# Optimization experiments

Hardware: AMD Instinct MI355X
Metric: run time of the kernel (lower is better)

## Reference

```python
import math
import jax, jax.numpy as jnp
from jax import lax

D_MODEL = 1024
BATCH = 4
SEQ = 4096
DEPTH = 2

CHUNK = 64
EPS = 1e-6
D_MIX = D_MODEL
CONV_K = 4

SSD_HEADS = 8
SSD_HEAD_DIM = 64
SSD_DIM = SSD_HEADS * SSD_HEAD_DIM
SSD_GROUPS = 2
SSD_STATE = 128
SSD_CONV_DIM = SSD_DIM + 2 * SSD_GROUPS * SSD_STATE

ATT_HEADS = 4
ATT_KV_HEADS = 2
ATT_HEAD_DIM = 64
ATT_DIM = ATT_HEADS * ATT_HEAD_DIM
ATT_KV_DIM = ATT_KV_HEADS * ATT_HEAD_DIM
WINDOW = 128
WIN_CHUNKS = WINDOW // CHUNK

GDN_HEADS = 4
GDN_HEAD_K = 64
GDN_HEAD_V = 64
GDN_KDIM = GDN_HEADS * GDN_HEAD_K
GDN_DIM = GDN_HEADS * GDN_HEAD_V
GDN_CONV_DIM = 2 * GDN_KDIM + GDN_DIM

FF = ((8 * D_MODEL // 3 + 255) // 256) * 256

IN_SIZES = (ATT_DIM, ATT_KV_DIM, ATT_KV_DIM,
            SSD_DIM, SSD_CONV_DIM, SSD_HEADS,
            GDN_CONV_DIM, GDN_DIM, GDN_HEADS, GDN_HEADS)
IN_COLS = sum(IN_SIZES)


def _offsets(sizes):
    out, acc = [], 0
    for s in sizes[:-1]:
        acc += s
        out.append(acc)
    return out


def rmsnorm(x, w):
    xf = x.astype(jnp.float32)
    y = xf * lax.rsqrt(jnp.mean(xf * xf, axis=-1, keepdims=True) + EPS)
    return (y * w.astype(jnp.float32)).astype(x.dtype)


def l2norm(x):
    return x * lax.rsqrt(jnp.sum(x * x, axis=-1, keepdims=True) + EPS)


def causal_dwconv(x, w, b=None):
    k = w.shape[0]
    t = x.shape[1]
    xp = jnp.pad(x, ((0, 0), (k - 1, 0), (0, 0)))
    y = xp[:, 0:t] * w[0]
    for i in range(1, k):
        y = y + xp[:, i:i + t] * w[i]
    if b is not None:
        y = y + b
    return y


def alibi_slopes(n):
    return 2.0 ** (-8.0 * jnp.arange(1, n + 1, dtype=jnp.float32) / n)


def lower_exp_diff(cs):
    n = cs.shape[-1]
    tril = jnp.tril(jnp.ones((n, n), dtype=bool))
    diff = cs[..., :, None] - cs[..., None, :]
    return jnp.where(tril, jnp.exp(jnp.where(tril, diff, 0.0)), 0.0)


def swa_sink_alibi(q, k, v, sinks):
    bsz, t = q.shape[0], q.shape[1]
    nc = t // CHUNK
    grp = ATT_HEADS // ATT_KV_HEADS
    band = (WIN_CHUNKS + 1) * CHUNK
    qc = q.reshape(bsz, nc, CHUNK, ATT_KV_HEADS, grp, ATT_HEAD_DIM)
    padw = ((0, 0), (WIN_CHUNKS * CHUNK, 0), (0, 0))
    kp = jnp.pad(k, padw).reshape(bsz, nc + WIN_CHUNKS, CHUNK, ATT_KV_HEADS, ATT_HEAD_DIM)
    vp = jnp.pad(v, padw).reshape(bsz, nc + WIN_CHUNKS, CHUNK, ATT_KV_HEADS, ATT_HEAD_DIM)
    kb = jnp.concatenate([kp[:, j:j + nc] for j in range(WIN_CHUNKS + 1)], axis=2)
    vb = jnp.concatenate([vp[:, j:j + nc] for j in range(WIN_CHUNKS + 1)], axis=2)
    s = jnp.einsum('bcikgd,bcjkd->bckgij', qc, kb).astype(jnp.float32) * (ATT_HEAD_DIM ** -0.5)
    qi = jnp.arange(CHUNK)[:, None]
    kj = jnp.arange(band)[None, :]
    dist = jnp.abs(qi + WIN_CHUNKS * CHUNK - kj).astype(jnp.float32)
    slopes = alibi_slopes(ATT_HEADS).reshape(ATT_KV_HEADS, grp)
    s = s - slopes[:, :, None, None] * dist
    key_chunk = jnp.arange(nc)[:, None] - WIN_CHUNKS + (jnp.arange(band) // CHUNK)[None, :]
    valid = key_chunk >= 0
    s = jnp.where(valid[None, :, None, None, None, :], s, -jnp.inf)
    sink = jnp.broadcast_to(sinks.astype(jnp.float32).reshape(1, 1, ATT_KV_HEADS, grp, 1, 1),
                            s.shape[:-1] + (1,))
    p = jax.nn.softmax(jnp.concatenate([s, sink], axis=-1), axis=-1)[..., :band]
    o = jnp.einsum('bckgij,bcjkd->bcikgd', p.astype(v.dtype), vb)
    return o.reshape(bsz, t, ATT_DIM)


def ssd_mixer(z, xbc, dt, conv_w, conv_b, dt_bias, a_log, d_skip, norm_w):
    bsz, t = xbc.shape[0], xbc.shape[1]
    nc = t // CHUNK
    hpg = SSD_HEADS // SSD_GROUPS
    xbc = jax.nn.silu(causal_dwconv(xbc, conv_w, conv_b)).astype(jnp.float32)
    xs, bm, cm = jnp.split(xbc, [SSD_DIM, SSD_DIM + SSD_GROUPS * SSD_STATE], axis=-1)
    xs = xs.reshape(bsz, t, SSD_HEADS, SSD_HEAD_DIM)
    bm = jnp.repeat(bm.reshape(bsz, t, SSD_GROUPS, SSD_STATE), hpg, axis=2)
    cm = jnp.repeat(cm.reshape(bsz, t, SSD_GROUPS, SSD_STATE), hpg, axis=2)
    dt = jax.nn.softplus(dt.astype(jnp.float32) + dt_bias.astype(jnp.float32))
    a = -jnp.exp(a_log.astype(jnp.float32))
    xc = (xs * dt[..., None]).reshape(bsz, nc, CHUNK, SSD_HEADS, SSD_HEAD_DIM)
    bc = bm.reshape(bsz, nc, CHUNK, SSD_HEADS, SSD_STATE)
    cc = cm.reshape(bsz, nc, CHUNK, SSD_HEADS, SSD_STATE)
    da = (dt * a).reshape(bsz, nc, CHUNK, SSD_HEADS).transpose(0, 3, 1, 2)
    a_cs = jnp.cumsum(da, axis=-1)
    lmat = lower_exp_diff(a_cs)
    scores = jnp.einsum('bclhn,bcshn->bhcls', cc, bc) * lmat
    y_diag = jnp.einsum('bhcls,bcshp->bclhp', scores, xc)
    decay_states = jnp.exp(a_cs[..., -1:] - a_cs)
    chunk_states = jnp.einsum('bclhn,bhcl,bclhp->bchpn', bc, decay_states, xc)
    chunk_decay = jnp.exp(a_cs[..., -1])

    def step(state, inp):
        new, dec = inp
        return state * dec[..., None, None] + new, state

    init = jnp.zeros((bsz, SSD_HEADS, SSD_HEAD_DIM, SSD_STATE), jnp.float32)
    _, prev = lax.scan(step, init, (chunk_states.transpose(1, 0, 2, 3, 4),
                                    chunk_decay.transpose(2, 0, 1)))
    prev = prev.transpose(1, 0, 2, 3, 4)
    y_off = jnp.einsum('bclhn,bchpn,bhcl->bclhp', cc, prev, jnp.exp(a_cs))
    y = (y_diag + y_off).reshape(bsz, t, SSD_HEADS, SSD_HEAD_DIM) + xs * d_skip.astype(jnp.float32)[:, None]
    g = y.reshape(bsz, t, SSD_DIM) * jax.nn.silu(z.astype(jnp.float32))
    g = g.reshape(bsz, t, SSD_GROUPS, SSD_DIM // SSD_GROUPS)
    g = g * lax.rsqrt(jnp.mean(g * g, axis=-1, keepdims=True) + EPS)
    return (g.reshape(bsz, t, SSD_DIM) * norm_w.astype(jnp.float32)).astype(z.dtype)


def gdn_mixer(qkv, z, b, a, conv_w, dt_bias, a_log, norm_w):
    bsz, t = qkv.shape[0], qkv.shape[1]
    nc = t // CHUNK
    qkv = jax.nn.silu(causal_dwconv(qkv, conv_w)).astype(jnp.float32)
    q, k, v = jnp.split(qkv, [GDN_KDIM, 2 * GDN_KDIM], axis=-1)
    q = l2norm(q.reshape(bsz, t, GDN_HEADS, GDN_HEAD_K)) * (GDN_HEAD_K ** -0.5)
    k = l2norm(k.reshape(bsz, t, GDN_HEADS, GDN_HEAD_K))
    v = v.reshape(bsz, t, GDN_HEADS, GDN_HEAD_V)
    beta = jax.nn.sigmoid(b.astype(jnp.float32))
    g = -jnp.exp(a_log.astype(jnp.float32)) * jax.nn.softplus(a.astype(jnp.float32) + dt_bias.astype(jnp.float32))

    def chunks(u):
        return u.reshape(bsz, nc, CHUNK, GDN_HEADS, u.shape[-1]).transpose(0, 3, 1, 2, 4)

    qc, kc, vc = chunks(q), chunks(k), chunks(v)
    betac = beta.reshape(bsz, nc, CHUNK, GDN_HEADS).transpose(0, 3, 1, 2)
    gc = jnp.cumsum(g.reshape(bsz, nc, CHUNK, GDN_HEADS).transpose(0, 3, 1, 2), axis=-1)
    decay = lower_exp_diff(gc)
    kbeta = kc * betac[..., None]
    strict = jnp.tril(jnp.einsum('bhcid,bhcjd->bhcij', kbeta, kc) * decay, -1)
    rhs = jnp.concatenate([vc * betac[..., None], kbeta * jnp.exp(gc)[..., None]], axis=-1)
    sol = lax.linalg.triangular_solve(strict, rhs, left_side=True, lower=True, unit_diagonal=True)
    u, w = jnp.split(sol, [GDN_HEAD_V], axis=-1)
    qk = jnp.einsum('bhcid,bhcjd->bhcij', qc, kc) * decay

    def step(state, inp):
        q_i, k_i, u_i, w_i, qk_i, g_i = inp
        v_new = u_i - jnp.einsum('bhld,bhde->bhle', w_i, state)
        o = (jnp.einsum('bhld,bhde->bhle', q_i * jnp.exp(g_i)[..., None], state)
             + jnp.einsum('bhls,bhse->bhle', qk_i, v_new))
        g_last = g_i[..., -1]
        state = (state * jnp.exp(g_last)[..., None, None]
                 + jnp.einsum('bhld,bhle->bhde', k_i * jnp.exp(g_last[..., None] - g_i)[..., None], v_new))
        return state, o

    xs = tuple(jnp.moveaxis(u_, 2, 0) for u_ in (qc, kc, u, w, qk, gc))
    init = jnp.zeros((bsz, GDN_HEADS, GDN_HEAD_K, GDN_HEAD_V), jnp.float32)
    _, o = lax.scan(step, init, xs)
    o = o.transpose(1, 0, 3, 2, 4).reshape(bsz, t, GDN_HEADS, GDN_HEAD_V)
    o = o * lax.rsqrt(jnp.mean(o * o, axis=-1, keepdims=True) + EPS) * norm_w.astype(jnp.float32)
    o = o * jax.nn.silu(z.astype(jnp.float32).reshape(bsz, t, GDN_HEADS, GDN_HEAD_V))
    return o.reshape(bsz, t, GDN_DIM).astype(z.dtype)


def setup_inputs(seed: int = 0) -> dict:
    key = jax.random.key(seed)
    ks = jax.random.split(key, 24)
    L = DEPTH

    def nrm(k, shape, scale):
        return jax.random.normal(k, shape, jnp.float32) * scale

    def gain(k, shape):
        return 1.0 + 0.05 * jax.random.normal(k, shape, jnp.float32)

    def dt_bias_init(k, shape):
        u = jax.random.uniform(k, shape, jnp.float32, math.log(1e-3), math.log(1e-1))
        dtv = jnp.exp(u)
        return dtv + jnp.log(-jnp.expm1(-dtv))

    def a_log_init(k, shape):
        return jnp.log(jax.random.uniform(k, shape, jnp.float32, 1.0, 16.0))

    return {
        "x": nrm(ks[0], (BATCH, SEQ, D_MODEL), 1.0),
        "pre_mix_norm": gain(ks[1], (L, D_MODEL)),
        "post_mix_norm": gain(ks[2], (L, D_MODEL)),
        "pre_ffn_norm": gain(ks[3], (L, D_MODEL)),
        "post_ffn_norm": gain(ks[4], (L, D_MODEL)),
        "w_in": nrm(ks[5], (L, D_MODEL, IN_COLS), D_MODEL ** -0.5),
        "w_out": nrm(ks[6], (L, D_MIX, D_MODEL), D_MIX ** -0.5),
        "attn_sinks": nrm(ks[7], (L, ATT_HEADS), 0.5),
        "ssd_conv_w": nrm(ks[8], (L, CONV_K, SSD_CONV_DIM), CONV_K ** -0.5),
        "ssd_conv_b": nrm(ks[9], (L, SSD_CONV_DIM), 0.01),
        "ssd_dt_bias": dt_bias_init(ks[10], (L, SSD_HEADS)),
        "ssd_A_log": a_log_init(ks[11], (L, SSD_HEADS)),
        "ssd_D": 1.0 + 0.1 * jax.random.normal(ks[12], (L, SSD_HEADS), jnp.float32),
        "ssd_norm_w": gain(ks[13], (L, SSD_DIM)),
        "gdn_conv_w": nrm(ks[14], (L, CONV_K, GDN_CONV_DIM), CONV_K ** -0.5),
        "gdn_dt_bias": dt_bias_init(ks[15], (L, GDN_HEADS)),
        "gdn_A_log": a_log_init(ks[16], (L, GDN_HEADS)),
        "gdn_norm_w": gain(ks[17], (L, GDN_HEAD_V)),
        "ffn_w_gate": nrm(ks[18], (L, D_MODEL, FF), D_MODEL ** -0.5),
        "ffn_w_up": nrm(ks[19], (L, D_MODEL, FF), D_MODEL ** -0.5),
        "ffn_w_down": nrm(ks[20], (L, FF, D_MODEL), FF ** -0.5),
    }


def reference(x, pre_mix_norm, post_mix_norm, pre_ffn_norm, post_ffn_norm, w_in, w_out,
              attn_sinks, ssd_conv_w, ssd_conv_b, ssd_dt_bias, ssd_A_log, ssd_D, ssd_norm_w,
              gdn_conv_w, gdn_dt_bias, gdn_A_log, gdn_norm_w, ffn_w_gate, ffn_w_up, ffn_w_down):
    offs = _offsets(IN_SIZES)
# ... rest of the reference not shown
```

## Files before the change

kernel.hip:

```cpp
#include <hip/hip_runtime.h>
#include <hip/hip_cooperative_groups.h>
#include <cstdio>
#include <cstdint>
namespace cg = cooperative_groups;
namespace pg8 {
#define PG8_LAS __attribute__((address_space(3)))
typedef unsigned short bf16_t;
typedef short bf16x8 __attribute__((ext_vector_type(8)));
typedef float f32x4 __attribute__((ext_vector_type(4)));
typedef unsigned u32x4 __attribute__((ext_vector_type(4)));
constexpr int BM = 256, BK = 64, HALF = 128, HTB = HALF * BK * 2  , STAGE_BYTES = 8 * HTB, NXCD = 8, WGM = 8;

__host__ __device__ __forceinline__ int lds_byte(int r, int c) { const int st = (r >> 4) * 2 + (c >> 5), rr = r & 15, cc = c & 31, ob = rr * 64 + cc * 2; return st * 1024 + (ob ^ (((ob >> 9) & 1) << 5)); }
__host__ __device__ __forceinline__ void stage_rc(int b, int& R, int& C) { const int st = b / 1024, sb = b % 1024, swz = sb ^ (((sb >> 9) & 1) << 5); R = (st >> 1) * 16 + swz / 64; C = (st & 1) * 32 + (swz % 64) / 2; }
__host__ __device__ __forceinline__ int perm32(int rho) { const int n = rho >> 4, i = rho & 15; return 8 * (i >> 2) + 4 * n + (i & 3); }

struct Unit { int pm, pn; };
struct Gemm { const bf16_t* A; const bf16_t* Bt; int M, N, K; };

struct StaticOrder {
    int nM, nN, nwg, G, c;
    __host__ __device__ void init(int M, int N, int G_, int c_) { nM = M / BM; nN = N / BM; nwg = nM * nN; G = G_; c = c_; }
    __host__ __device__ bool next(int i, Unit& u) const {
        const long L = (long)i * G + c; if (L >= nwg) return false;
        int wgid = (int)L; { const int q = nwg / NXCD, r = nwg % NXCD, xcd = wgid % NXCD, off = wgid / NXCD; wgid = (xcd < r ? xcd * (q + 1) : r * (q + 1) + (xcd - r) * q) + off; }
        const int nig = WGM * nN, gid = wgid / nig, fm = gid * WGM, gsz = (nM - fm) < WGM ? (nM - fm) : WGM;
        u.pm = fm + ((wgid % nig) % gsz); u.pn = (wgid % nig) / gsz; return true;
    }
    __device__ __forceinline__ void a_ready(const Unit&) const {}
    __device__ __forceinline__ void done(const Unit&) const {}
};

__device__ __forceinline__ unsigned cvt_pk_bf16(float lo, float hi) { unsigned r; asm volatile("v_cvt_pk_bf16_f32 %0, %1, %2" : "=v"(r) : "v"(lo), "v"(hi)); return r; }
typedef float f32x2 __attribute__((ext_vector_type(2)));
typedef unsigned u32x2 __attribute__((ext_vector_type(2)));
__device__ __forceinline__ float silu_f(float x) { return x * __builtin_amdgcn_rcpf(1.0f + __expf(-x)); }
struct EpiStoreBf16 {
    static constexpr bool PERM = true, AFTER_DRAIN = false;
    bf16_t* O; int ldc;
    __device__ __forceinline__ void operator()(const f32x4 (&acc)[2][2][4][2], const Unit& u, int wr, int wc, int fr, int fq) const {
        const int row0 = u.pm * BM + wr * 64 + fr, col0 = u.pn * BM + wc * 32 + 8 * fq;
#pragma unroll
        for (int ai = 0; ai < 2; ++ai)
#pragma unroll
            for (int m = 0; m < 4; ++m) { bf16_t* rowp = O + (size_t)(row0 + ai * HALF + m * 16) * ldc + col0;
#pragma unroll
                for (int bj = 0; bj < 2; ++bj) { const f32x4 v0 = acc[ai][bj][m][0], v1 = acc[ai][bj][m][1];
                    u32x4 w; w.x = cvt_pk_bf16(v0[0], v0[1]); w.y = cvt_pk_bf16(v0[2], v0[3]); w.z = cvt_pk_bf16(v1[0], v1[1]); w.w = cvt_pk_bf16(v1[2], v1[3]);
                    *(u32x4*)(rowp + bj * HALF) = w; } }
    }
};
struct EpiStoreF32 {
    static constexpr bool PERM = true, AFTER_DRAIN = false;
    float* O; int ldc;
    __device__ __forceinline__ void operator()(const f32x4 (&acc)[2][2][4][2], const Unit& u, int wr, int wc, int fr, int fq) const {
        const int row0 = u.pm * BM + wr * 64 + fr, col0 = u.pn * BM + wc * 32 + 8 * fq;
#pragma unroll
        for (int ai = 0; ai < 2; ++ai)
#pragma unroll
            for (int m = 0; m < 4; ++m) { float* rowp = O + (size_t)(row0 + ai * HALF + m * 16) * ldc + col0;
#pragma unroll
                for (int bj = 0; bj < 2; ++bj) { *(f32x4*)(rowp + bj * HALF) = acc[ai][bj][m][0]; *(f32x4*)(rowp + bj * HALF + 4) = acc[ai][bj][m][1]; } }
    }
};
struct EpiSwiGLU {
    static constexpr bool PERM = true, AFTER_DRAIN = false;
// ... 111 lines not shown
                for (int m = 0; m < 4; ++m)
#pragma unroll
                    for (int n = 0; n < 2; ++n) acc[a][b][m][n] = (f32x4){0.f, 0.f, 0.f, 0.f};
        cur = nxt; cA = nA; cB = nB; ++ui;
        if constexpr (ALIGN_EPI) { if (wr == 1) PG8_BAR; }
    }
    PG8_WAIT_V(0);
    if constexpr (!ALIGN_EPI) { if (wr == 0) PG8_BAR; }
    PG8_BAR;
    if constexpr (Epi::AFTER_DRAIN) { E.fused(acc, cur, wr, wc, fr, fq, lds, wid, lane); S.done(cur); }
#undef PG8_SA
#undef PG8_SB
#undef PG8_STAGE
#undef PG8_LDA
#undef PG8_LDB
#undef PG8_MMA
#undef PG8_WAIT_V
#undef PG8_WAIT_L
#undef PG8_BAR
#undef PG8_SCHED
}
}
constexpr int BATCH = 4, SEQ = 4096, DM = 1024, NCH = 64, CH = 64, MTOK = BATCH * SEQ, DEPTH = 2;
constexpr int NPROJ = 3072, IN_COLS = 3088, FF = 2816;
constexpr float EPS = 1e-6f;
constexpr size_t MiB = 1u << 20;
constexpr size_t WS_SMALL = 1 * MiB, WS_ACS = 2 * MiB, WS_CDEC = 2 * MiB + 512 * 1024, WS_EGL = 2 * MiB + 768 * 1024;
constexpr size_t WS_WIN = 3 * MiB, WS_WOUT = 9 * MiB, WS_WGU = 11 * MiB, WS_WDN = 22 * MiB;
constexpr size_t WS_XN = 28 * MiB;
constexpr size_t WS_GU = 28 * MiB, WS_GW = 36 * MiB, WS_GQE = 44 * MiB, WS_GQK = 52 * MiB, WS_GKDT = 244 * MiB;
constexpr size_t WS_PROJ = 60 * MiB, WS_H = 60 * MiB;
constexpr size_t WS_MIX = 156 * MiB;
constexpr size_t WS_STATES = 188 * MiB, WS_YPART = 220 * MiB, WS_CCONV = 236 * MiB, WS_TMP = 188 * MiB;
constexpr size_t WS_END = 252 * MiB;
constexpr int LDS_BYTES = 147456;
#ifndef REP_C
#define REP_C 1
#endif
#ifndef REP_P1
#define REP_P1 1
#endif
#ifndef REP_DS
#define REP_DS 1
#endif
#ifndef RP3_MMA
#define RP3_MMA 1
#endif
#ifndef REP_GEMM
#define REP_GEMM 1
#endif
#ifndef REP_ATT
#define REP_ATT 1
#endif
#ifndef RG_CONV
#define RG_CONV 1
#endif
#ifndef RG_KK
#define RG_KK 1
#endif
#ifndef RG_SOLVE
#define RG_SOLVE 1
#endif
#ifndef REP_C1
#define REP_C1 1
#endif
#ifndef REP_C2
// ... 57 lines not shown
    const int k0 = 64 * kb, n0 = 32 * nb;
#pragma unroll 8
    for (int i = 0; i < 32; ++i) { const int kk = 2 * i + (lane >> 5); scr[kk * 33 + (lane & 31)] = W[(size_t)(k0 + kk) * ldw + col0 + n0 + (lane & 31)]; }
    asm volatile("s_waitcnt lgkmcnt(0)" ::: "memory");
    const int c = lane & 7;
#pragma unroll
    for (int j = 0; j < 4; ++j) { const int n = (lane >> 3) + 8 * j; const LAS float* s = scr + (8 * c) * 33 + n;
        u32x4 o; o.x = pk2(s[0 * 33], s[1 * 33]); o.y = pk2(s[2 * 33], s[3 * 33]); o.z = pk2(s[4 * 33], s[5 * 33]); o.w = pk2(s[6 * 33], s[7 * 33]);
        *(u32x4*)(WT + (size_t)(drow0 + (n0 + n) * rs) * K + k0 + 8 * c) = o; }
    asm volatile("s_waitcnt lgkmcnt(0)" ::: "memory");
}
DEV void convert_weights(const Params& p, int l, LAS unsigned char* lds, int gw, int NGW, int wave, int lane) {
    LAS float* scr = (LAS float*)(lds + wave * 8448);
    const float* win = p.w_in + (size_t)l * DM * IN_COLS; const float* wout = p.w_out + (size_t)l * DM * DM;
    const float* wg = p.w_gate + (size_t)l * DM * FF; const float* wu = p.w_up + (size_t)l * DM * FF; const float* wd = p.w_down + (size_t)l * FF * DM;
    bf16* WIN = (bf16*)(p.ws + WS_WIN); bf16* WOUT = (bf16*)(p.ws + WS_WOUT); bf16* WGU = (bf16*)(p.ws + WS_WGU); bf16* WDN = (bf16*)(p.ws + WS_WDN);
    constexpr int I_IN = 16 * 96, I_OUT = 16 * 32, I_G = 16 * 88, I_D = 44 * 32;
    constexpr int NIT = I_IN + I_OUT + 2 * I_G + I_D;
    for (int it = gw; it < NIT; it += NGW) {
        int r = it;
        if (r < I_IN) { const int kb = r / 96, nb = r % 96;
            if (nb < 64) tr_item(win, IN_COLS, 0, WIN, DM, 0, 1, scr, kb, nb, lane); else tr_item(win, IN_COLS, 2056, WIN, DM, 2048, 1, scr, kb, nb - 64, lane);
            continue; } r -= I_IN;
        if (r < I_OUT) { tr_item(wout, DM, 0, WOUT, DM, 0, 1, scr, r / 32, r % 32, lane); continue; } r -= I_OUT;
        if (r < I_G) { tr_item(wg, FF, 0, WGU, DM, 0, 2, scr, r / 88, r % 88, lane); continue; } r -= I_G;
        if (r < I_G) { tr_item(wu, FF, 0, WGU, DM, 1, 2, scr, r / 88, r % 88, lane); continue; } r -= I_G;
        tr_item(wd, DM, 0, WDN, FF, 0, 1, scr, r / 32, r % 32, lane);
    }
}
DEV void stage_small(const Params& p, int l, LAS float* wsT, int tid) {
    const float* win = p.w_in + (size_t)l * DM * IN_COLS;
    for (int idx = tid; idx < 16 * DM; idx += 512) { const int k = idx >> 4, c = idx & 15; const int sc = c < 8 ? 2048 + c : 3072 + c; wsT[c * DM + k] = win[(size_t)k * IN_COLS + sc]; }
}
template <int MODE>
DEV void rowpass(const float* res, const bf16* tmp, const float* wpost, const float* wnext, float* xout, bf16* XN, float* SMALL, const LAS float* wsT, int gw, int NGW, int lane) {
    f32x4 wp[4], wn[4];
#pragma unroll
    for (int j = 0; j < 4; ++j) {
        if (MODE != 0) wp[j] = *((const f32x4*)wpost + lane + 64 * j);
        if (MODE != 3) wn[j] = *((const f32x4*)wnext + lane + 64 * j);
    }
    for (int m = gw; m < MTOK; m += NGW) {
        f32x4 v[4];
#pragma unroll
        for (int j = 0; j < 4; ++j) v[j] = *((const f32x4*)(res + (size_t)m * DM) + lane + 64 * j);
        if (MODE != 0) {
            f32x4 t[4]; float ss = 0.f;
#pragma unroll
            for (int j = 0; j < 4; ++j) { const u32x2 tw = *((const u32x2*)(tmp + (size_t)m * DM) + lane + 64 * j); t[j] = (f32x4){bflo(tw.x), bfhi(tw.x), bflo(tw.y), bfhi(tw.y)}; ss += (t[j].x * t[j].x + t[j].y * t[j].y) + (t[j].z * t[j].z + t[j].w * t[j].w); }
            const float rstd = rsqrtf(wave_sum(ss) * (1.0f / DM) + EPS);
#pragma unroll
            for (int j = 0; j < 4; ++j) { v[j] = v[j] + t[j] * rstd * wp[j]; *((f32x4*)(xout + (size_t)m * DM) + lane + 64 * j) = v[j]; }
        }
        if (MODE != 3) {
            float ss = 0.f;
#pragma unroll
            for (int j = 0; j < 4; ++j) ss += (v[j].x * v[j].x + v[j].y * v[j].y) + (v[j].z * v[j].z + v[j].w * v[j].w);
            const float rstd = rsqrtf(wave_sum(ss) * (1.0f / DM) + EPS);
#pragma unroll
            for (int j = 0; j < 4; ++j) { v[j] = v[j] * rstd * wn[j];
                u32x2 o; o.x = pk2(v[j].x, v[j].y); o.y = pk2(v[j].z, v[j].w); *((u32x2*)(XN + (size_t)m * DM) + lane + 64 * j) = o; }
            if (MODE == 0 || MODE == 2) {
                float mine = 0.f;
#pragma unroll
                for (int c = 0; c < 16; ++c) { float s = 0.f; asm volatile("" ::: "memory");
#pragma unroll
                    for (int j = 0; j < 4; ++j) { const f32x4 w = *((const LAS f32x4*)(wsT + c * DM) + lane + 64 * j); s += (v[j].x * w.x + v[j].y * w.y) + (v[j].z * w.z + v[j].w * w.w); }
                    s = red16_sum(s); mine = ((lane & 15) == c) ? s : mine; }
                mine += __shfl_xor(mine, 16); mine += __shfl_xor(mine, 32);
                if (lane < 16) SMALL[(size_t)m * 16 + lane] = mine;
            }
        }
    }
}

DEV void attn_unit(const Params& p, int l, int u, LAS unsigned char* lds, int tid) {
    asm volatile("" : "+v"(tid));
    const int b = u >> 7, c = (u >> 1) & 63, kvh = u & 1, wave = tid >> 6, lane = tid & 63;
    const bf16* PROJ = (const bf16*)(p.ws + WS_PROJ); bf16* MIX = (bf16*)(p.ws + WS_MIX);
    LAS bf16* Qs = (LAS bf16*)lds;
    LAS bf16* Ks = Qs + 128 * 72;
    LAS bf16* Vt = Ks + 192 * 72;
    LAS bf16* Ps = Vt + 64 * 200;
    const size_t t0 = (size_t)b * SEQ + (size_t)c * CH;
    {
// ... 217 lines not shown
    for (int rq_ = 0; rq_ < RP3_MMA; ++rq_) {
#pragma unroll
    for (int ti = 0; ti < 8; ++ti) { const int tt = (wave & 1) * 8 + ti, mt = tt >> 2, nt = tt & 3;
        acc[ti] = mma_tile(Prev + h * 64 * 136 + nt * 16 * 136, 136, Cm + mt * 16 * 136, 136, 128, lane, (f32x4){0.f, 0.f, 0.f, 0.f}); }
    asm volatile("" ::: "memory"); }
    __syncthreads();
#pragma unroll
    for (int ti = 0; ti < 8; ++ti) { const int tt = (wave & 1) * 8 + ti, mt = tt >> 2, nt = tt & 3, lr = mt * 16 + (lane & 15), p0 = nt * 16 + (lane >> 4) * 4;
        const float ea = __expf(acsS[h * 64 + lr]);
        f32x4 gv;
        gv.x = (bflo(ry[ti].x) + ea * acc[ti][0]) * silu(bflo(rz[ti].x)); gv.y = (bfhi(ry[ti].x) + ea * acc[ti][1]) * silu(bfhi(rz[ti].x));
        gv.z = (bflo(ry[ti].y) + ea * acc[ti][2]) * silu(bflo(rz[ti].y)); gv.w = (bfhi(ry[ti].y) + ea * acc[ti][3]) * silu(bfhi(rz[ti].y));
        *(LAS f32x4*)(Gb + lr * 260 + h * 64 + p0) = gv; }
    __syncthreads();
    {
        const int lr = tid >> 3, part = tid & 7;
        const f32x4* nwp = (const f32x4*)(p.snorm_w + (size_t)l * 512 + g * 256 + part * 32);
        f32x4 nw[8], v[8]; float ss = 0.f;
#pragma unroll
        for (int k = 0; k < 8; ++k) nw[k] = nwp[k];
#pragma unroll
        for (int k = 0; k < 8; ++k) { v[k] = *(const LAS f32x4*)(Gb + lr * 260 + part * 32 + k * 4); ss += (v[k].x * v[k].x + v[k].y * v[k].y) + (v[k].z * v[k].z + v[k].w * v[k].w); }
        ss = red8_sum(ss);
        const float rstd = rsqrtf(ss * (1.0f / 256.0f) + EPS);
        bf16* dst = MIX + (t0 + lr) * DM + 256 + g * 256 + part * 32;
#pragma unroll
        for (int k = 0; k < 4; ++k) { const f32x4 a = v[2 * k] * rstd * nw[2 * k], bq = v[2 * k + 1] * rstd * nw[2 * k + 1];
            u32x4 o; o.x = pk2(a.x, a.y); o.y = pk2(a.z, a.w); o.z = pk2(bq.x, bq.y); o.w = pk2(bq.z, bq.w);
            *(u32x4*)(dst + 8 * k) = o; }
    }
    __syncthreads();
}

DEV void gdn_pre_unit(const Params& p, int l, int u, LAS unsigned char* lds, int tid) {
    asm volatile("" : "+v"(tid));
    const int b = u >> 8, c = (u >> 2) & 63, hg = u & 3, wave = tid >> 6, lane = tid & 63;
    const int ub = (b * 4 + hg) * 64 + c;
    const bf16* PROJ = (const bf16*)(p.ws + WS_PROJ); const float* SMALL = (const float*)(p.ws + WS_SMALL);
    bf16* GU = (bf16*)(p.ws + WS_GU) + (size_t)ub * 4096; bf16* GW = (bf16*)(p.ws + WS_GW) + (size_t)ub * 4096; bf16* GQE = (bf16*)(p.ws + WS_GQE) + (size_t)ub * 4096;
    bf16* GQK = (bf16*)(p.ws + WS_GQK) + (size_t)ub * 4096; bf16* GKDT = (bf16*)(p.ws + WS_GKDT) + (size_t)ub * 4096; float* EGL = (float*)(p.ws + WS_EGL);
    LAS bf16* Raw = (LAS bf16*)lds;
    LAS float* Xn = (LAS float*)lds;
    LAS float* Qs = (LAS float*)(lds + 25728);
    LAS float* Ks = Qs + 64 * 65;
    LAS float* Vs = Ks + 64 * 65;
    LAS float* Am = Vs + 64 * 65;
    LAS float* betaS = Am + 64 * 64;
    LAS float* gcS = betaS + 64;
    LAS float* scwS = gcS + 64;
    LAS float* egS = scwS + 64;
    LAS float* kdS = egS + 64;
    LAS float* R = kdS + 64;
    LAS float* At = R + 64 * 128;
    LAS float* Dv = At + 64 * 64;
    const size_t t0 = (size_t)b * SEQ + (size_t)c * CH;
    u32x4 rr[4];
#pragma unroll
    for (int k = 0; k < 4; ++k) { const int idx = tid + k * 512, row = idx / 24, rem = idx % 24, seg = rem >> 3, v = rem & 7;
        rr[k] = (u32x4){0u, 0u, 0u, 0u};
        if (idx < 67 * 24 && (c > 0 || row >= 3)) rr[k] = *(const u32x4*)(PROJ + (size_t)((long)t0 - 3 + row) * NPROJ + 2048 + seg * 256 + hg * 64 + v * 8); }
    if (wave == 0) {
        const float beta = frcp(1.0f + expf(-SMALL[(t0 + lane) * 16 + 8 + hg]));
        const float gg = -expf(p.gA_log[l * 4 + hg]) * softplus(SMALL[(t0 + lane) * 16 + 12 + hg] + p.gdt_bias[l * 4 + hg]);
        const float gc = wave_incl_scan(gg, lane);
        const float glast = rdlane(gc, 63), eg = expf(gc);
        betaS[lane] = beta; gcS[lane] = gc; scwS[lane] = beta * eg; egS[lane] = eg; kdS[lane] = expf(glast - gc);
        if (lane == 63) EGL[ub] = eg;
    }
#pragma unroll
    for (int k = 0; k < 4; ++k) { const int idx = tid + k * 512, row = idx / 24, rem = idx % 24;
        if (idx < 67 * 24) *(LAS u32x4*)(Raw + row * 192 + rem * 8) = rr[k]; }
    __syncthreads();
    for (int rq_ = 0; rq_ < RG_CONV; ++rq_)
#pragma unroll
    for (int seg = 0; seg < 3; ++seg) {
        const float* cw = p.gconv_w + (size_t)l * 3072 + seg * 256 + hg * 64 + lane; const float w0 = cw[0], w1 = cw[768], w2 = cw[1536], w3 = cw[2304];
        LAS float* dst = seg == 0 ? Qs : (seg == 1 ? Ks : Vs);
        const int r0 = wave * 8;
        float x0 = bf2f(Raw[(r0 + 0) * 192 + seg * 64 + lane]), x1 = bf2f(Raw[(r0 + 1) * 192 + seg * 64 + lane]), x2 = bf2f(Raw[(r0 + 2) * 192 + seg * 64 + lane]);
#pragma unroll
        for (int r = 0; r < 8; ++r) { const float x3 = bf2f(Raw[(r0 + r + 3) * 192 + seg * 64 + lane]);
            float y = silu(w0 * x0 + w1 * x1 + w2 * x2 + w3 * x3);
            if (seg < 2) { const float ss = wave_sum(y * y); y *= rsqrtf(ss + EPS); if (seg == 0) y *= 0.125f; }
            dst[(r0 + r) * 65 + lane] = y; x0 = x1; x1 = x2; x2 = x3; }
    }
    __syncthreads();
    for (int rq_ = 0; rq_ < RG_KK; ++rq_)
    {
        for (int t = wave; t < 20; t += 8) {
            const bool isqk = t >= 10; const int idx = isqk ? t - 10 : t;
            const int mt = idx >= 6 ? 3 : (idx >= 3 ? 2 : (idx >= 1 ? 1 : 0)), nt = idx - mt * (mt + 1) / 2;
            const LAS float* ap = (isqk ? Qs : Ks) + (mt * 16 + (lane & 15)) * 65 + (lane >> 4);
            const LAS float* bp = Ks + (nt * 16 + (lane & 15)) * 65 + (lane >> 4);
            f32x4 acc = (f32x4){0.f, 0.f, 0.f, 0.f};
#pragma unroll
            for (int ks = 0; ks < 16; ++ks) acc = __builtin_amdgcn_mfma_f32_16x16x4f32(ap[ks * 4], bp[ks * 4], acc, 0, 0, 0);
            const int j = nt * 16 + (lane & 15), i0 = mt * 16 + (lane >> 4) * 4; const float gj = gcS[j];
            float v[4];
#pragma unroll
            for (int jj = 0; jj < 4; ++jj) { const int i = i0 + jj; const float dec = (j <= i) ? __expf(gcS[i] - gj) : 0.f;
                v[jj] = isqk ? acc[jj] * dec : ((j < i) ? betaS[i] * acc[jj] * dec : 0.f); }
            if (!isqk) {
#pragma unroll
                for (int jj = 0; jj < 4; ++jj) Am[(i0 + jj) * 64 + j] = v[jj];
                *(LAS f32x4*)(At + j * 64 + i0) = (f32x4){v[0], v[1], v[2], v[3]};
            } else {
#pragma unroll
                for (int jj = 0; jj < 4; ++jj) GQK[(i0 + jj) * 64 + j] = (bf16)f2bf(v[jj]);
            }
        }
        { const int e0 = tid * 8, i = e0 >> 6, j = e0 & 63; if ((j >> 4) > (i >> 4)) *(u32x4*)(GQK + e0) = (u32x4){0u, 0u, 0u, 0u}; }
    }
    __syncthreads();
    for (int rq_ = 0; rq_ < RG_SOLVE; ++rq_) {
    if (wave == 7) {
        const int bb = lane >> 4, cc = lane & 15;
        float x[16];
#pragma unroll
        for (int i = 0; i < 16; ++i) {
            float acc = (i == cc) ? 1.f : 0.f;
#pragma unroll
            for (int q4 = 0; q4 < 4; ++q4) if (q4 * 4 < i) { const f32x4 a = *(const LAS f32x4*)(Am + (bb * 16 + i) * 64 + bb * 16 + q4 * 4);
                if (q4 * 4 + 0 < i) acc -= a.x * x[q4 * 4 + 0];
                if (q4 * 4 + 1 < i) acc -= a.y * x[q4 * 4 + 1];
                if (q4 * 4 + 2 < i) acc -= a.z * x[q4 * 4 + 2];
                if (q4 * 4 + 3 < i) acc -= a.w * x[q4 * 4 + 3]; }
            x[i] = acc;
            Dv[bb * 256 + i * 16 + cc] = acc;
        }
    } else {
#pragma unroll 4
        for (int e = tid; e < 8192; e += 448) { const int i = e >> 7, col = e & 127;
            R[e] = (col < 64) ? Vs[i * 65 + col] * betaS[i] : Ks[i * 65 + col - 64] * scwS[i]; }
#pragma unroll 4
        for (int e = tid; e < 4096; e += 448) { const int r = e >> 6, d = e & 63;
            GQE[e] = (bf16)f2bf(Qs[r * 65 + d] * egS[r]);
            GKDT[e] = (bf16)f2bf(Ks[d * 65 + r] * kdS[d]); }
    }
    __syncthreads();
    {
        const int col = tid & 127, q = tid >> 7;
        bf16* dstg = (col >= 64 ? GW : GU) + (col & 63);
#pragma unroll 1
        for (int rb = 0; rb < 4; ++rb) {
            if (rb > 0) {
                LAS float* rp = R + (16 * rb + 4 * q) * 128 + col;
                float r0 = rp[0], r1 = rp[128], r2 = rp[256], r3 = rp[384];
                const LAS float* xp = Xn + col; const LAS float* ap = At + 16 * rb + 4 * q;
#pragma unroll 8
                for (int j = 0; j < 16 * rb; ++j) { const float xj = xp[j * 128]; const f32x4 a = *(const LAS f32x4*)(ap + j * 64);
                    r0 -= a.x * xj; r1 -= a.y * xj; r2 -= a.z * xj; r3 -= a.w * xj; }
                rp[0] = r0; rp[128] = r1; rp[256] = r2; rp[384] = r3;
                __syncthreads();
            }
            float rv[16];
#pragma unroll
            for (int jj = 0; jj < 16; ++jj) rv[jj] = R[(16 * rb + jj) * 128 + col];
#pragma unroll
            for (int k = 0; k < 4; ++k) { const int ii = 4 * q + k; const LAS f32x4* dp = (const LAS f32x4*)(Dv + rb * 256 + ii * 16);
                const f32x4 d0 = dp[0], d1 = dp[1], d2 = dp[2], d3 = dp[3];
                const float acc = ((d0.x * rv[0] + d0.y * rv[1]) + (d0.z * rv[2] + d0.w * rv[3])) + ((d1.x * rv[4] + d1.y * rv[5]) + (d1.z * rv[6] + d1.w * rv[7]))
                                + ((d2.x * rv[8] + d2.y * rv[9]) + (d2.z * rv[10] + d2.w * rv[11])) + ((d3.x * rv[12] + d3.y * rv[13]) + (d3.z * rv[14] + d3.w * rv[15]));
                Xn[(16 * rb + ii) * 128 + col] = acc; dstg[(16 * rb + ii) * 64] = (bf16)f2bf(acc); }
            __syncthreads();
        }
    }
    }
}
DEV void gdn_scan_block(const Params& p, int bh2, LAS unsigned char* lds, int tid) {
// ... 193 lines not shown
    bf16* XN = (bf16*)(p.ws + WS_XN); float* SMALL = (float*)(p.ws + WS_SMALL); bf16* TMP = (bf16*)(p.ws + WS_TMP);
    bf16* PROJ = (bf16*)(p.ws + WS_PROJ); bf16* MIX = (bf16*)(p.ws + WS_MIX); bf16* HB = (bf16*)(p.ws + WS_H);
    LAS float* wsT = (LAS float*)(lds + 69632);
    volatile LAS unsigned* misc = (volatile LAS unsigned*)(lds + 147200);
    if (tid < 4) misc[tid] = 0u;
    __syncthreads();
    XcdBarrier xbar = xcd_barrier_post((unsigned*)p.ws, misc);
#define GSYNC() xcd_barrier(xbar)

#define PHASE_IDS() int tidp = threadIdx.x; int lq = l; asm volatile("" : "+v"(tidp), "+s"(lq)); const int lanep = tidp & 63; const int wavep = __builtin_amdgcn_readfirstlane(tidp >> 6); const int gwp = bx * 8 + wavep; (void)lanep; (void)gwp; (void)lq
#pragma unroll 1
    for (int l = 0; l < DEPTH; ++l) {
        {
            PHASE_IDS();
            convert_weights(p, lq, lds, gwp, NGW, wavep, lanep);
            if (lq == 0) {
                stage_small(p, 0, wsT, tidp);
                __syncthreads();
                rowpass<0>(p.x, nullptr, nullptr, p.pre_mix, nullptr, XN, SMALL, wsT, gwp, NGW, lanep);
            }
        }
        if (l == 0) grid.sync(); else GSYNC();
#ifdef REP_SYNC
        for (int rep = 0; rep < REP_SYNC; ++rep) GSYNC();
#endif
        {
            pg8::Gemm g{XN, (const bf16*)(p.ws + WS_WIN), MTOK, NPROJ, DM}; pg8::StaticOrder S; S.init(MTOK, NPROJ, G, bx);
            pg8::EpiStoreBf16 E{PROJ, NPROJ};
            for (int rg_ = 0; rg_ < REP_GEMM; ++rg_) { if (rg_) GSYNC(); pg8::gemm_phase<pg8::EpiStoreBf16, pg8::StaticOrder, true, true>(lds, g, S, E); }
        }
        GSYNC();
        {
            PHASE_IDS();
            for (int rep = 0; rep < REP_C; ++rep) { if (rep) GSYNC(); for (int u = bx; u < 1024; u += G) gdn_pre_unit(p, lq, u, lds, tidp); }
        }
        GSYNC();
        {
            PHASE_IDS();
            for (int rep = 0; rep < REP_D; ++rep) { if (rep) GSYNC();
            if (bx < 32) { for (int r2 = 0; r2 < REP_DS; ++r2) gdn_scan_block(p, bx, lds, tidp); }
            else { for (int u = bx - 32; u < 1024; u += G - 32) { if (u < 512) { for (int r2 = 0; r2 < REP_P1; ++r2) ssd_p1_unit(p, lq, u, lds, tidp); } else { for (int r2 = 0; r2 < REP_ATT; ++r2) attn_unit(p, lq, u - 512, lds, tidp); } } } }
        }
        GSYNC();
        {
            PHASE_IDS();
            for (int vb = bx; vb < 256; vb += G) ssd_scan_all(p, vb, lds, tidp);
        }
        GSYNC();
        {
            PHASE_IDS();
            for (int rep = 0; rep < REP_E; ++rep) {
                if (rep) GSYNC();
                for (int u = bx; u < 512; u += G) ssd_p3_unit(p, lq, u, lds, tidp);
            }
            gdn_post(p, lq, gwp, NGW, lanep);
        }
        GSYNC();
        {
            pg8::Gemm g{MIX, (const bf16*)(p.ws + WS_WOUT), MTOK, DM, DM}; pg8::StaticOrder S; S.init(MTOK, DM, G, bx);
            pg8::EpiStoreBf16 E{TMP, DM};
            for (int rg_ = 0; rg_ < REP_GEMM; ++rg_) { if (rg_) GSYNC(); pg8::gemm_phase<pg8::EpiStoreBf16, pg8::StaticOrder, true, true>(lds, g, S, E); }
        }
        GSYNC();
        {
            PHASE_IDS();
            rowpass<1>(lq == 0 ? p.x : p.out, TMP, p.post_mix + (size_t)lq * DM, p.pre_ffn + (size_t)lq * DM, p.out, XN, nullptr, wsT, gwp, NGW, lanep);
        }
        GSYNC();
        {
            pg8::Gemm g{XN, (const bf16*)(p.ws + WS_WGU), MTOK, 2 * FF, DM}; pg8::StaticOrder S; S.init(MTOK, 2 * FF, G, bx);
            pg8::EpiSwiGLU E{HB, FF};
            for (int rg_ = 0; rg_ < REP_GEMM; ++rg_) { if (rg_) GSYNC(); pg8::gemm_phase<pg8::EpiSwiGLU, pg8::StaticOrder, true, true>(lds, g, S, E); }
        }
        GSYNC();
        {
            pg8::Gemm g{HB, (const bf16*)(p.ws + WS_WDN), MTOK, DM, FF}; pg8::StaticOrder S; S.init(MTOK, DM, G, bx);
            pg8::EpiStoreBf16 E{TMP, DM};
            for (int rg_ = 0; rg_ < REP_GEMM; ++rg_) { if (rg_) GSYNC(); pg8::gemm_phase<pg8::EpiStoreBf16, pg8::StaticOrder, true, true>(lds, g, S, E); }
        }
        GSYNC();
        {
            PHASE_IDS();
            if (lq + 1 < DEPTH) {
                stage_small(p, lq + 1, wsT, tidp);
                __syncthreads();
                rowpass<2>(p.out, TMP, p.post_ffn + (size_t)lq * DM, p.pre_mix + (size_t)(lq + 1) * DM, p.out, XN, SMALL, wsT, gwp, NGW, lanep);
                __syncthreads();
            } else {
                rowpass<3>(p.out, TMP, p.post_ffn + (size_t)lq * DM, nullptr, p.out, nullptr, nullptr, wsT, gwp, NGW, lanep);
            }
        }
    }
}

extern "C" void kernel_launch(void* const* d_in, const int* in_sizes, int n_in, void* d_out, int out_size, void* d_ws, size_t ws_size, hipStream_t stream) {
    static int grid = 0;
    if (grid == 0) {
        if (n_in != 21 || out_size != MTOK * DM || ws_size < WS_END) { fprintf(stderr, "kernel_launch: unexpected shapes (n_in %d out %d ws %zu)\n", n_in, out_size, ws_size); grid = -1; return; }
        int dev = 0, cus = 0, per_cu = 0;
        hipGetDevice(&dev); hipDeviceGetAttribute(&cus, hipDeviceAttributeMultiprocessorCount, dev);
        if (hipFuncSetAttribute((const void*)fwd_megakernel, hipFuncAttributeMaxDynamicSharedMemorySize, LDS_BYTES) != hipSuccess) { fprintf(stderr, "kernel_launch: hipFuncSetAttribute failed\n"); grid = -1; return; }
        hipOccupancyMaxActiveBlocksPerMultiprocessor(&per_cu, (const void*)fwd_megakernel, 512, LDS_BYTES);
        if (per_cu < 1) { fprintf(stderr, "kernel_launch: occupancy query says %d blocks per CU\n", per_cu); per_cu = 1; }
        (void)hipGetLastError();
        grid = cus;
    }
    if (grid < 0) return;
    if (hipMemsetAsync(d_ws, 0, 16384, stream) != hipSuccess) { fprintf(stderr, "kernel_launch: memset of the barrier words failed\n"); return; }
    Params p{};
    const float** pp = (const float**)&p;
    for (int i = 0; i < 21; ++i) pp[i] = (const float*)d_in[i];
    p.out = (float*)d_out; p.ws = (unsigned char*)d_ws;
    void* args[] = {&p};
    hipError_t e = hipLaunchCooperativeKernel((const void*)fwd_megakernel, dim3(grid), dim3(512), args, LDS_BYTES, stream);
    if (e != hipSuccess) fprintf(stderr, "cooperative launch failed: %s (grid %d)\n", hipGetErrorString(e), grid);
}
```

Before: 1.405 ms.

## Prefetch rows and GDN inputs, store mid-layer residual in bf16, move gdn_post

```diff
diff --git a/kernel.hip b/kernel.hip
--- a/kernel.hip
+++ b/kernel.hip
@@ -31,7 +31,8 @@
     __device__ __forceinline__ void done(const Unit&) const {}
 };
 
-__device__ __forceinline__ unsigned cvt_pk_bf16(float lo, float hi) { unsigned r; asm volatile("v_cvt_pk_bf16_f32 %0, %1, %2" : "=v"(r) : "v"(lo), "v"(hi)); return r; }
+typedef float f32x2c __attribute__((ext_vector_type(2))); typedef __bf16 bf16x2c __attribute__((ext_vector_type(2)));
+__device__ __forceinline__ unsigned cvt_pk_bf16(float lo, float hi) { const f32x2c v = {lo, hi}; const bf16x2c b = __builtin_convertvector(v, bf16x2c); return __builtin_bit_cast(unsigned, b); }
 typedef float f32x2 __attribute__((ext_vector_type(2)));
 typedef unsigned u32x2 __attribute__((ext_vector_type(2)));
 __device__ __forceinline__ float silu_f(float x) { return x * __builtin_amdgcn_rcpf(1.0f + __expf(-x)); }
@@ -209,6 +210,7 @@
 constexpr size_t WS_PROJ = 60 * MiB, WS_H = 60 * MiB;
 constexpr size_t WS_MIX = 156 * MiB;
 constexpr size_t WS_STATES = 188 * MiB, WS_YPART = 220 * MiB, WS_CCONV = 236 * MiB, WS_TMP = 188 * MiB;
+constexpr size_t WS_X1 = 220 * MiB;
 constexpr size_t WS_END = 252 * MiB;
 constexpr int LDS_BYTES = 147456;
 #ifndef REP_C
@@ -332,25 +334,36 @@
     const float* win = p.w_in + (size_t)l * DM * IN_COLS;
     for (int idx = tid; idx < 16 * DM; idx += 512) { const int k = idx >> 4, c = idx & 15; const int sc = c < 8 ? 2048 + c : 3072 + c; wsT[c * DM + k] = win[(size_t)k * IN_COLS + sc]; }
 }
-template <int MODE>
-DEV void rowpass(const float* res, const bf16* tmp, const float* wpost, const float* wnext, float* xout, bf16* XN, float* SMALL, const LAS float* wsT, int gw, int NGW, int lane) {
+template <int MODE, bool RB = false, bool OB = false>
+DEV void rowpass(const void* res_, const bf16* tmp, const float* wpost, const float* wnext, void* xout_, bf16* XN, float* SMALL, const LAS float* wsT, int gw, int NGW, int lane) {
+    const float* res = (const float*)res_; const bf16* res16 = (const bf16*)res_; float* xout = (float*)xout_; bf16* xout16 = (bf16*)xout_;
     f32x4 wp[4], wn[4];
 #pragma unroll
     for (int j = 0; j < 4; ++j) {
         if (MODE != 0) wp[j] = *((const f32x4*)wpost + lane + 64 * j);
         if (MODE != 3) wn[j] = *((const f32x4*)wnext + lane + 64 * j);
     }
+    f32x4 nv[4]; u32x2 nv16[4]; u32x2 ntw[4];
+#pragma unroll
+    for (int j = 0; j < 4; ++j) { if (RB) nv16[j] = *((const u32x2*)(res16 + (size_t)gw * DM) + lane + 64 * j); else nv[j] = *((const f32x4*)(res + (size_t)gw * DM) + lane + 64 * j);
+        if (MODE != 0) ntw[j] = *((const u32x2*)(tmp + (size_t)gw * DM) + lane + 64 * j); }
     for (int m = gw; m < MTOK; m += NGW) {
-        f32x4 v[4];
-#pragma unroll
-        for (int j = 0; j < 4; ++j) v[j] = *((const f32x4*)(res + (size_t)m * DM) + lane + 64 * j);
+        f32x4 v[4]; u32x2 ctw[4];
+#pragma unroll
+        for (int j = 0; j < 4; ++j) { if (RB) v[j] = (f32x4){bflo(nv16[j].x), bfhi(nv16[j].x), bflo(nv16[j].y), bfhi(nv16[j].y)}; else v[j] = nv[j]; if (MODE != 0) ctw[j] = ntw[j]; }
+        { const int mn = (m + NGW < MTOK) ? m + NGW : m;
+#pragma unroll
+            for (int j = 0; j < 4; ++j) { if (RB) nv16[j] = *((const u32x2*)(res16 + (size_t)mn * DM) + lane + 64 * j); else nv[j] = *((const f32x4*)(res + (size_t)mn * DM) + lane + 64 * j);
+                if (MODE != 0) ntw[j] = *((const u32x2*)(tmp + (size_t)mn * DM) + lane + 64 * j); } }
         if (MODE != 0) {
             f32x4 t[4]; float ss = 0.f;
 #pragma unroll
-            for (int j = 0; j < 4; ++j) { const u32x2 tw = *((const u32x2*)(tmp + (size_t)m * DM) + lane + 64 * j); t[j] = (f32x4){bflo(tw.x), bfhi(tw.x), bflo(tw.y), bfhi(tw.y)}; ss += (t[j].x * t[j].x + t[j].y * t[j].y) + (t[j].z * t[j].z + t[j].w * t[j].w); }
+            for (int j = 0; j < 4; ++j) { const u32x2 tw = ctw[j]; t[j] = (f32x4){bflo(tw.x), bfhi(tw.x), bflo(tw.y), bfhi(tw.y)}; ss += (t[j].x * t[j].x + t[j].y * t[j].y) + (t[j].z * t[j].z + t[j].w * t[j].w); }
             const float rstd = rsqrtf(wave_sum(ss) * (1.0f / DM) + EPS);
 #pragma unroll
-            for (int j = 0; j < 4; ++j) { v[j] = v[j] + t[j] * rstd * wp[j]; *((f32x4*)(xout + (size_t)m * DM) + lane + 64 * j) = v[j]; }
+            for (int j = 0; j < 4; ++j) { v[j] = v[j] + t[j] * rstd * wp[j];
+                if (OB) { u32x2 o; o.x = pk2(v[j].x, v[j].y); o.y = pk2(v[j].z, v[j].w); *((u32x2*)(xout16 + (size_t)m * DM) + lane + 64 * j) = o; }
+                else *((f32x4*)(xout + (size_t)m * DM) + lane + 64 * j) = v[j]; }
         }
         if (MODE != 3) {
             float ss = 0.f;
@@ -634,7 +647,19 @@
     __syncthreads();
 }
 
-DEV void gdn_pre_unit(const Params& p, int l, int u, LAS unsigned char* lds, int tid) {
+struct GdnPF { u32x4 rr[4]; float sb, sa; };
+DEV void gdn_pre_issue(const Params& p, int u, int tid, GdnPF& pf) {
+    const int b = u >> 8, c = (u >> 2) & 63, hg = u & 3, lane = tid & 63;
+    const bf16* PROJ = (const bf16*)(p.ws + WS_PROJ); const float* SMALL = (const float*)(p.ws + WS_SMALL);
+    const size_t t0 = (size_t)b * SEQ + (size_t)c * CH;
+#pragma unroll
+    for (int k = 0; k < 4; ++k) { const int idx = tid + k * 512, row = idx / 24, rem = idx % 24, seg = rem >> 3, v = rem & 7;
+        pf.rr[k] = (u32x4){0u, 0u, 0u, 0u};
+        if (idx < 67 * 24 && (c > 0 || row >= 3)) pf.rr[k] = *(const u32x4*)(PROJ + (size_t)((long)t0 - 3 + row) * NPROJ + 2048 + seg * 256 + hg * 64 + v * 8); }
+    pf.sb = 0.f; pf.sa = 0.f;
+    if ((tid >> 6) == 0) { pf.sb = SMALL[(t0 + lane) * 16 + 8 + hg]; pf.sa = SMALL[(t0 + lane) * 16 + 12 + hg]; }
+}
+DEV void gdn_pre_unit(const Params& p, int l, int u, int unext, LAS unsigned char* lds, int tid, GdnPF& pf) {
     asm volatile("" : "+v"(tid));
     const int b = u >> 8, c = (u >> 2) & 63, hg = u & 3, wave = tid >> 6, lane = tid & 63;
     const int ub = (b * 4 + hg) * 64 + c;
@@ -656,14 +681,9 @@
     LAS float* At = R + 64 * 128;
     LAS float* Dv = At + 64 * 64;
     const size_t t0 = (size_t)b * SEQ + (size_t)c * CH;
-    u32x4 rr[4];
-#pragma unroll
-    for (int k = 0; k < 4; ++k) { const int idx = tid + k * 512, row = idx / 24, rem = idx % 24, seg = rem >> 3, v = rem & 7;
-        rr[k] = (u32x4){0u, 0u, 0u, 0u};
-        if (idx < 67 * 24 && (c > 0 || row >= 3)) rr[k] = *(const u32x4*)(PROJ + (size_t)((long)t0 - 3 + row) * NPROJ + 2048 + seg * 256 + hg * 64 + v * 8); }
     if (wave == 0) {
-        const float beta = frcp(1.0f + expf(-SMALL[(t0 + lane) * 16 + 8 + hg]));
-        const float gg = -expf(p.gA_log[l * 4 + hg]) * softplus(SMALL[(t0 + lane) * 16 + 12 + hg] + p.gdt_bias[l * 4 + hg]);
+        const float beta = frcp(1.0f + expf(-pf.sb));
+        const float gg = -expf(p.gA_log[l * 4 + hg]) * softplus(pf.sa + p.gdt_bias[l * 4 + hg]);
         const float gc = wave_incl_scan(gg, lane);
         const float glast = rdlane(gc, 63), eg = expf(gc);
         betaS[lane] = beta; gcS[lane] = gc; scwS[lane] = beta * eg; egS[lane] = eg; kdS[lane] = expf(glast - gc);
@@ -671,7 +691,7 @@
     }
 #pragma unroll
     for (int k = 0; k < 4; ++k) { const int idx = tid + k * 512, row = idx / 24, rem = idx % 24;
-        if (idx < 67 * 24) *(LAS u32x4*)(Raw + row * 192 + rem * 8) = rr[k]; }
+        if (idx < 67 * 24) *(LAS u32x4*)(Raw + row * 192 + rem * 8) = pf.rr[k]; }
     __syncthreads();
     for (int rq_ = 0; rq_ < RG_CONV; ++rq_)
 #pragma unroll
@@ -714,6 +734,7 @@
         { const int e0 = tid * 8, i = e0 >> 6, j = e0 & 63; if ((j >> 4) > (i >> 4)) *(u32x4*)(GQK + e0) = (u32x4){0u, 0u, 0u, 0u}; }
     }
     __syncthreads();
+    if (unext >= 0) gdn_pre_issue(p, unext, tid, pf);
     for (int rq_ = 0; rq_ < RG_SOLVE; ++rq_) {
     if (wave == 7) {
         const int bb = lane >> 4, cc = lane & 15;
@@ -736,7 +757,7 @@
             R[e] = (col < 64) ? Vs[i * 65 + col] * betaS[i] : Ks[i * 65 + col - 64] * scwS[i]; }
 #pragma unroll 4
         for (int e = tid; e < 4096; e += 448) { const int r = e >> 6, d = e & 63;
-            GQE[e] = (bf16)f2bf(Qs[r * 65 + d] * egS[r]);
+            if (rq_ == 0) GQE[e] = (bf16)f2bf(Qs[r * 65 + d] * egS[r]);
             GKDT[e] = (bf16)f2bf(Ks[d * 65 + r] * kdS[d]); }
     }
     __syncthreads();
@@ -996,7 +1017,9 @@
         GSYNC();
         {
             PHASE_IDS();
-            for (int rep = 0; rep < REP_C; ++rep) { if (rep) GSYNC(); for (int u = bx; u < 1024; u += G) gdn_pre_unit(p, lq, u, lds, tidp); }
+            for (int rep = 0; rep < REP_C; ++rep) { if (rep) GSYNC();
+            GdnPF pf; if (bx < 1024) gdn_pre_issue(p, bx, tidp, pf);
+            for (int u = bx; u < 1024; u += G) gdn_pre_unit(p, lq, u, (u + G < 1024) ? u + G : -1, lds, tidp, pf); }
         }
         GSYNC();
         {
@@ -1009,6 +1032,7 @@
         {
             PHASE_IDS();
             for (int vb = bx; vb < 256; vb += G) ssd_scan_all(p, vb, lds, tidp);
+            gdn_post(p, lq, gwp, NGW, lanep);
         }
         GSYNC();
         {
@@ -1017,7 +1041,6 @@
                 if (rep) GSYNC();
                 for (int u = bx; u < 512; u += G) ssd_p3_unit(p, lq, u, lds, tidp);
             }
-            gdn_post(p, lq, gwp, NGW, lanep);
         }
         GSYNC();
         {
@@ -1028,7 +1051,7 @@
         GSYNC();
         {
             PHASE_IDS();
-            rowpass<1>(lq == 0 ? p.x : p.out, TMP, p.post_mix + (size_t)lq * DM, p.pre_ffn + (size_t)lq * DM, p.out, XN, nullptr, wsT, gwp, NGW, lanep);
+            rowpass<1, false, true>(lq == 0 ? p.x : p.out, TMP, p.post_mix + (size_t)lq * DM, p.pre_ffn + (size_t)lq * DM, p.ws + WS_X1, XN, nullptr, wsT, gwp, NGW, lanep);
         }
         GSYNC();
         {
@@ -1048,10 +1071,10 @@
             if (lq + 1 < DEPTH) {
                 stage_small(p, lq + 1, wsT, tidp);
                 __syncthreads();
-                rowpass<2>(p.out, TMP, p.post_ffn + (size_t)lq * DM, p.pre_mix + (size_t)(lq + 1) * DM, p.out, XN, SMALL, wsT, gwp, NGW, lanep);
+                rowpass<2, true, false>(p.ws + WS_X1, TMP, p.post_ffn + (size_t)lq * DM, p.pre_mix + (size_t)(lq + 1) * DM, p.out, XN, SMALL, wsT, gwp, NGW, lanep);
                 __syncthreads();
             } else {
-                rowpass<3>(p.out, TMP, p.post_ffn + (size_t)lq * DM, nullptr, p.out, nullptr, nullptr, wsT, gwp, NGW, lanep);
+                rowpass<3, true, false>(p.ws + WS_X1, TMP, p.post_ffn + (size_t)lq * DM, nullptr, p.out, nullptr, nullptr, wsT, gwp, NGW, lanep);
             }
         }
     }
```

Result: faster. 1.371 ms (-2.4%).
